# Optimization experiments

Measured on AMD Instinct MI355X. Metric: run time of the kernel, lower is better.

## Reference

```python
import math
import jax, jax.numpy as jnp
from jax import lax
import numpy as np

D_MODEL = 2048
BATCH = 32
SEQ = 256
DEPTH = 4
DEC_BATCH = 4
DEC_SEQ = 2048
PAST_LEN = 256

GRID_W = 64
WIN_R = 8
WIN_C = 16
N_HEADS_A = 16
HEAD_DIM_A = 64
W_A = N_HEADS_A * HEAD_DIM_A
Q_BLOCK = 128
N_HEADS_R = 16
HEAD_DIM_R = 64
W_R = N_HEADS_R * HEAD_DIM_R
LORA_W = 64
LORA_A = 64
LORA_G = 128
GN_EPS = 64e-5
W_C = 1024
POS_BANDS = 16
POS_EMB = 1 + 2 * POS_BANDS
FILTER_HIDDEN = 64
HY_TARGET = 1e-2
HY_FAST = 0.3
HY_SLOW = 1.5
D_FF = 4 * D_MODEL
N_MOD = 6
N_IN = 3 * W_A + 3 * W_R + 3 * W_C + 3 * D_MODEL
NORM_EPS = 1e-6
NEG_INF = -1e30


def rms_norm(x, g):
    xf = x.astype(jnp.float32)
    y = xf * lax.rsqrt(jnp.mean(xf * xf, -1, keepdims=True) + NORM_EPS)
    return (y * g.astype(jnp.float32)).astype(x.dtype)


def ada_modulation(cvec, w_mod, b_mod):
    m = jax.nn.silu(cvec) @ w_mod + b_mod
    return jnp.split(m[:, None, :], N_MOD, axis=-1)


def short_conv3(x, w, b):
    xp = jnp.pad(x, ((0, 0), (1, 1), (0, 0)))
    return xp[:, :-2] * w[0] + xp[:, 1:-1] * w[1] + xp[:, 2:] * w[2] + b


def attn_context(q, k, v):
    B, S, H, dh = q.shape
    nb = S // Q_BLOCK
    qb = jnp.moveaxis(q.reshape(B, nb, Q_BLOCK, H, dh), 1, 0)
    scale = HEAD_DIM_A ** -0.5

    def block(qi):
        s = jnp.einsum('bqhd,bkhd->bhqk', qi, k).astype(jnp.float32) * scale
        p = jax.nn.softmax(s, axis=-1).astype(v.dtype)
        return jnp.einsum('bhqk,bkhd->bqhd', p, v)

    o = lax.map(block, qb)
    return jnp.moveaxis(o, 0, 1).reshape(B, S, H * dh)


def na_indices(rows):
    wr = min(WIN_R, rows)
    r = np.arange(rows)
    r0 = np.clip(r - wr // 2, 0, rows - wr)
    key_rows = r0[:, None] + np.arange(wr)[None, :]
    dr = key_rows - r[:, None] + (WIN_R - 1)
    cq = np.arange(GRID_W)
    c0 = np.clip(cq - WIN_C // 2, 0, GRID_W - WIN_C)
    ck = np.arange(GRID_W)
    col_ok = (ck[None, :] >= c0[:, None]) & (ck[None, :] < c0[:, None] + WIN_C)
    dc = np.clip(ck[None, :] - cq[:, None], -(WIN_C - 1), WIN_C - 1) + (WIN_C - 1)
    mask = np.broadcast_to(col_ok[:, None, :], (GRID_W, wr, GRID_W)).reshape(GRID_W, wr * GRID_W)
    return wr, key_rows, dr, dc, mask


def attn_latent(q, k, v, k_ctx, v_ctx, rpb):
    B, L, H, dh = q.shape
    rows = L // GRID_W
    wr, key_rows, dr, dc, mask = na_indices(rows)
    nl = wr * GRID_W
    qg = q.reshape(B, rows, GRID_W, H, dh)
    kg = k.reshape(B, rows, GRID_W, H, dh)[:, key_rows].reshape(B, rows, nl, H, dh)
    vg = v.reshape(B, rows, GRID_W, H, dh)[:, key_rows].reshape(B, rows, nl, H, dh)
    scale = HEAD_DIM_A ** -0.5
    s_loc = jnp.einsum('brqhd,brkhd->bhrqk', qg, kg).astype(jnp.float32) * scale
    bias = rpb[:, dr[:, None, :, None], dc[None, :, None, :]]
    bias = bias.reshape(H, rows, GRID_W, nl).astype(jnp.float32)
    s_loc = jnp.where(mask, s_loc + bias[None], NEG_INF)
    s_ctx = jnp.einsum('brqhd,bkhd->bhrqk', qg, k_ctx).astype(jnp.float32) * scale
    p = jax.nn.softmax(jnp.concatenate([s_loc, s_ctx], -1), axis=-1).astype(v.dtype)
    o = (jnp.einsum('bhrqk,brkhd->brqhd', p[..., :nl], vg)
         + jnp.einsum('bhrqk,bkhd->brqhd', p[..., nl:], v_ctx))
    return o.reshape(B, L, H * dh)


def wkv_step(S, inp):
    r_t, w_t, k_t, v_t, kk_t, b_t = inp
    sa = jnp.einsum('behvk,behk->behv', S, -kk_t)
    S = S * w_t[..., None, :] + sa[..., None] * b_t[..., None, :] + v_t[..., None] * k_t[..., None, :]
    y = jnp.einsum('behvk,behk->behv', S, r_t)
    return S, y


def rwkv_branch(h, rkv, S0, lp):
    B, L, _ = h.shape
    f32 = jnp.float32
    heads = lambda t: t.reshape(t.shape[:-1] + (N_HEADS_R, HEAD_DIM_R))
    rkv = short_conv3(rkv, lp['wkv_conv_w'], lp['wkv_conv_b']).astype(f32)
    r, k, v = [heads(t) for t in jnp.split(rkv, 3, -1)]
    kk = k * heads(lp['wkv_k_k'].astype(f32))
    kk = kk * lax.rsqrt(jnp.sum(kk * kk, -1, keepdims=True) + 1e-12)
    lw = jnp.tanh(jnp.einsum('bld,edr->bler', h, lp['wkv_w1']).astype(f32))
    w_log = lp['wkv_w0'].astype(f32) + jnp.einsum('bler,erc->blec', lw, lp['wkv_w2'].astype(f32))
    decay = heads(jnp.exp(-jnp.exp(-jax.nn.softplus(-w_log) - 0.5)))
    la = jnp.einsum('bld,edr->bler', h, lp['wkv_a1']).astype(f32)
    a = heads(jax.nn.sigmoid(lp['wkv_a0'].astype(f32)
                             + jnp.einsum('bler,erc->blec', la, lp['wkv_a2'].astype(f32))))
    k_dir = k[:, :, None] * (1.0 + (a - 1.0) * heads(lp['wkv_k_a'].astype(f32)))
    kk_dir = jnp.broadcast_to(kk[:, :, None], a.shape)
    r_dir = jnp.broadcast_to(r[:, :, None], a.shape)
    v_dir = jnp.broadcast_to(v[:, :, None], a.shape)

    def orient(t):
        return jnp.stack([t[:, :, 0], jnp.flip(t[:, :, 1], 1)], 2)

    xs = tuple(jnp.moveaxis(orient(t), 1, 0)
               for t in (r_dir, decay, k_dir, v_dir, kk_dir, kk_dir * a))
    S_fin, ys = lax.scan(wkv_step, S0.astype(f32), xs)
    ys = jnp.moveaxis(ys, 0, 1)
    y = ys[:, :, 0] + jnp.flip(ys[:, :, 1], 1)
    mu = jnp.mean(y, -1, keepdims=True)
    var = jnp.mean(jnp.square(y - mu), -1, keepdims=True)
    yn = ((y - mu) * lax.rsqrt(var + GN_EPS)).reshape(B, L, W_R)
    yn = yn * lp['wkv_gn_g'].astype(f32) + lp['wkv_gn_b'].astype(f32)
    bonus = (jnp.sum(r * k * lp['wkv_r_k'].astype(f32), -1, keepdims=True) * v).reshape(B, L, W_R)
    g = (jax.nn.sigmoid(h @ lp['wkv_g1']) @ lp['wkv_g2']).astype(f32)
    return ((yn + bonus) * g).astype(h.dtype), S_fin


def hyena_pos_features(L):
    t = np.linspace(0.0, 1.0, L, dtype=np.float32)[:, None]
    w = 2.0 * np.pi * np.arange(L, dtype=np.float32)[:, None] / L
    f = np.linspace(1e-4, POS_BANDS - 1, POS_BANDS, dtype=np.float32)[None, :]
    z = np.concatenate([t, np.cos(f * w), -np.sin(f * w)], -1).astype(np.float32)
    dist = (np.abs(np.arange(L) - L // 2).astype(np.float32) / L)[:, None]
    deltas = np.abs(np.linspace(math.log(HY_TARGET) / HY_SLOW, math.log(HY_TARGET) / HY_FAST,
                                W_C, dtype=np.float32))[None, :]
    window = np.exp(-dist * deltas).astype(np.float32)
    return z, window


def hyena_branch(u, lp):
    B, L, _ = u.shape
    f32 = jnp.float32
    u = short_conv3(u, lp['hy_conv_w'], lp['hy_conv_b'])
    x0, x1, vv = jnp.split(u, 3, -1)
    z_pos, window = hyena_pos_features(L)
    freq = lp['hy_freq'].astype(f32)
    t = jnp.sin(freq * (z_pos @ lp['hy_f1'].astype(f32) + lp['hy_fb1'].astype(f32)))
    t = jnp.sin(freq * (t @ lp['hy_f2'].astype(f32) + lp['hy_fb2'].astype(f32)))
    filt = (t @ lp['hy_f3'].astype(f32)) * window
    filt = filt / (jnp.sum(jnp.abs(filt), 0, keepdims=True) + 1e-6)
    z = (vv * x1).astype(f32)
    n = 2 * L
    y = jnp.fft.irfft(jnp.fft.rfft(z, n=n, axis=1) * jnp.fft.rfft(filt, n=n, axis=0)[None],
                      n=n, axis=1)[:, L // 2: L // 2 + L]
    y = y + z * lp['hy_d'].astype(f32)
    return (x0.astype(f32) * y).astype(u.dtype)


def trunk_layer(x, cvec, lp, ctx_k=None, ctx_v=None, S0=None):
    B, L, _ = x.shape
    sh1, sc1, ga1, sh2, sc2, ga2 = ada_modulation(cvec, lp['w_mod'], lp['b_mod'])
    h = rms_norm(x, lp['ln1']) * (1.0 + sc1) + sh1
    proj = h @ lp['w_in']
    s1 = 3 * W_A
    s2 = s1 + 3 * W_R
    s3 = s2 + 3 * W_C
    qkv, rkv, hyu, gl = jnp.split(proj, [s1, s2, s3], -1)
    q, k, v = [t.reshape(B, L, N_HEADS_A, HEAD_DIM_A) for t in jnp.split(qkv, 3, -1)]
    if ctx_k is None:
        o_a = attn_context(q, k, v)
        S0 = jnp.zeros((B, 2, N_HEADS_R, HEAD_DIM_R, HEAD_DIM_R), jnp.float32)
    else:
        o_a = attn_latent(q, k, v, ctx_k, ctx_v, lp['rpb'])
    o_r, S_fin = rwkv_branch(h, rkv, S0, lp)
    o_c = hyena_branch(hyu, lp)
    g_a, g_r, g_c = jnp.split(jax.nn.sigmoid(gl), 3, -1)
    merged = g_a * (o_a @ lp['w_pa']) + g_r * (o_r @ lp['w_pr']) + g_c * (o_c @ lp['w_pc'])
    x = x + ga1 * (merged @ lp['w_out'])
    h2 = rms_norm(x, lp['ln2']) * (1.0 + sc2) + sh2
    f = jnp.square(jax.nn.relu(h2 @ lp['w_ff1'] + lp['b_ff1'])) @ lp['w_ff2'] + lp['b_ff2']
    x = x + ga2 * f
    return x, k, v, S_fin.astype(x.dtype)


def setup_inputs(seed: int = 0) -> dict:
    key = jax.random.key(seed)
    keys = iter(jax.random.split(key, 96))

    def nrm(shape, scale):
        return scale * jax.random.normal(next(keys), shape, jnp.float32)

    D = D_MODEL
    inp = {}
    inp['x_prompt'] = nrm((BATCH, SEQ, D), 1.0)
    inp['x_sample'] = nrm((DEC_BATCH, DEC_SEQ, D), 1.0)
    inp['cache_k'] = nrm((DEC_BATCH, DEPTH, PAST_LEN, N_HEADS_A, HEAD_DIM_A), 1.0)
    inp['cache_v'] = nrm((DEC_BATCH, DEPTH, PAST_LEN, N_HEADS_A, HEAD_DIM_A), 1.0)
    inp['state_wkv'] = nrm((DEC_BATCH, DEPTH, 2, N_HEADS_R, HEAD_DIM_R, HEAD_DIM_R), 0.5)
    inp['c'] = nrm((DEC_BATCH, D), 1.0)
    inp['c_ctx'] = nrm((D,), 1.0)
    inp['ln1_g'] = 1.0 + nrm((DEPTH, D), 0.01)
    inp['ln2_g'] = 1.0 + nrm((DEPTH, D), 0.01)
    inp['w_mod'] = nrm((DEPTH, D, N_MOD * D), 0.5 * D ** -0.5)
    inp['b_mod'] = nrm((DEPTH, N_MOD * D), 0.01)
    inp['w_in'] = nrm((DEPTH, D, N_IN), D ** -0.5)
    inp['rpb'] = nrm((DEPTH, N_HEADS_A, 2 * WIN_R - 1, 2 * WIN_C - 1), 0.1)
    inp['wkv_conv_w'] = nrm((DEPTH, 3, 3 * W_R), 0.5)
    inp['wkv_conv_b'] = nrm((DEPTH, 3 * W_R), 0.01)
    inp['wkv_w0'] = -1.0 + nrm((DEPTH, 2, W_R), 0.5)
    inp['wkv_w1'] = nrm((DEPTH, 2, D, LORA_W), D ** -0.5)
# ... rest of the reference not shown
```

## Files before the change

### kernel.hip

```cpp
#include <hip/hip_runtime.h>
#include <cstdio>
#include <cstdint>

#ifndef MK_MULTI
#define MK_MULTI 0
#endif

#define GAS __attribute__((address_space(1)))
#define LAS __attribute__((address_space(3)))
typedef unsigned short bf16;
typedef short bf16x8 __attribute__((ext_vector_type(8)));
typedef short s16x4 __attribute__((ext_vector_type(4)));
typedef float f32x4 __attribute__((ext_vector_type(4)));
typedef float f32x2 __attribute__((ext_vector_type(2)));
typedef float f32x16 __attribute__((ext_vector_type(16)));
typedef unsigned u32x4 __attribute__((ext_vector_type(4)));
typedef unsigned u32x2 __attribute__((ext_vector_type(2)));
typedef __bf16 bf16x2_t __attribute__((ext_vector_type(2)));

constexpr int D = 2048, DEPTH = 4, NPR = 8192  , M = 16384, DFF = 8192;
constexpr int NPROJ = 15872;
constexpr int COL_K = 1024, COL_V = 2048, COL_R = 3072, COL_X0 = 6144, COL_X1 = 7168, COL_VV = 8192, COL_GL = 9216, COL_LW = 15360, COL_G1A = 15488;
constexpr int L_P = 256, L_S = 2048;

// ... 514 lines not shown
    {   bf16* FS = (bf16*)(ws + WS_FS); bf16* FP = (bf16*)(ws + WS_FP);
        for (int i = gw * 64 + F.lane; i < DEPTH * 1024 * 72; i += NGW * 64) { const int row = i / 72, p = i % 72; const int m = p < 32 ? p : p - 32 + 32;
            FS[(size_t)row * LPS + (p < 32 ? p : L_S + p)] = 0; FP[(size_t)row * LPP + (p < 32 ? p : L_P + p)] = 0; (void)m; }
    }
}

__device__ __forceinline__ void prologue1(const Frame& F, const Args& a) {
    unsigned char* ws = WSP(F);
    const int gw = F.bid * 8 + F.wave, NGW = F.G * 8;
    {   const float* PART = (const float*)(ws + WS_Q); float* MOD = (float*)(ws + WS_MOD);
        for (int i = (F.bid * 8 + F.wave) * 64 + F.lane; i < DEPTH * 5 * 12288 / 4; i += F.G * 8 * 64) {
            const int l = i / (5 * 3072), j4 = (i % 3072) * 4;
            f32x4 s = *(const f32x4*)(INP(F, I_BMOD) + l * 12288 + j4);
#pragma unroll
            for (int ds = 0; ds < 8; ++ds) s += ((const f32x4*)PART)[(size_t)ds * (DEPTH * 5 * 3072) + i];
            ((f32x4*)MOD)[i] = s; }
    }
    const float* T2 = (const float*)(ws + WS_T2);
    float* FNORM = (float*)(ws + WS_CTL) + CW_FNORM;
    const int items_s = DEPTH * 16 * (L_S / 64), items_p = DEPTH * 16 * (L_P / 64);
    for (int it = gw; it < items_s + items_p; it += NGW) {
        int sel, l, cg, tc;
        if (it < items_s) { sel = 0; l = it / (16 * 32); cg = (it / 32) % 16; tc = it % 32; } else { const int r = it - items_s; sel = 1; l = r / (16 * 4); cg = (r / 4) % 16; tc = r % 4; }
        const int L = sel ? L_P : L_S, c = cg * 64 + F.lane;
        const float* f3 = INP(F, I_F3) + (size_t)l * 64 * 1024 + c;
        float w3[64];
#pragma unroll
        for (int j = 0; j < 64; ++j) w3[j] = f3[(size_t)j * 1024];
        const float delta = fabsf(-3.0701134573253946f + (float)c * ((-15.350567286626973f + 3.0701134573253946f) / 1023.0f));
        bf16* dst = sel ? (bf16*)(ws + WS_FP) + ((size_t)l * 1024 + c) * LPP : (bf16*)(ws + WS_FS) + ((size_t)l * 1024 + c) * LPS;
        float asum = 0.f;
        for (int tt = 0; tt < 64; ++tt) {
            const int t = tc * 64 + tt;
            const float tv = T2[(((size_t)l * 2 + sel) * L_S + t) * 64 + F.lane];
            float s = 0.f;
#pragma unroll
            for (int j = 0; j < 64; ++j) s += __int_as_float(__builtin_amdgcn_readlane(__float_as_int(tv), j)) * w3[j];
            const float dist = fabsf((float)(t - L / 2)) / (float)L;
            const float fv = s * __expf(-dist * delta);
            asum += fabsf(fv);
            dst[32 + (L - 1 - t)] = f2bf(fv);
        }
        atomicAdd(FNORM + ((size_t)l * 2 + sel) * 1024 + c, asum);
    }
}

__device__ __forceinline__ void norm_phase(const Frame& F, const float* xp, const float* xs, float* xcopy, const float* g, const float* mod, int i_sh, int i_sc, bf16* hout) {
    const int gw = F.bid * 8 + F.wave, NGW = F.G * 8;
    for (int row = gw; row < M; row += NGW) {
        const float* xr = row < NPR ? xp + (size_t)row * D : xs + (size_t)(row - NPR) * D;
        const float* mr = mod + (size_t)pg8::modrow(row) * 12288;
        f32x4 v[8]; float ss = 0.f;
#pragma unroll
        for (int j = 0; j < 8; ++j) { v[j] = ((const f32x4*)xr)[F.lane + 64 * j]; ss += (v[j][0] * v[j][0] + v[j][1] * v[j][1]) + (v[j][2] * v[j][2] + v[j][3] * v[j][3]); }
        const float rstd = 1.0f / sqrtf(wave_sum(ss) * (1.0f / D) + 1e-6f);
        if (xcopy) {
#pragma unroll
            for (int j = 0; j < 8; ++j) ((f32x4*)(xcopy + (size_t)row * D))[F.lane + 64 * j] = v[j]; }
#pragma unroll
        for (int j = 0; j < 8; ++j) {
            const f32x4 gg = ((const f32x4*)g)[F.lane + 64 * j], sc = ((const f32x4*)(mr + i_sc * D))[F.lane + 64 * j], sh = ((const f32x4*)(mr + i_sh * D))[F.lane + 64 * j];
            const f32x4 o = v[j] * rstd * gg * (1.0f + sc) + sh;
            ((u32x2*)(hout + (size_t)row * D))[F.lane + 64 * j] = (u32x2){cvtpk(o[0], o[1]), cvtpk(o[2], o[3])};
        }
    }
}
__device__ __forceinline__ void final_norm_phase(const Frame& F, float* x, const float* g) {
    const int gw = F.bid * 8 + F.wave, NGW = F.G * 8;
    for (int row = gw; row < M; row += NGW) {
        float* xr = x + (size_t)row * D;
        f32x4 v[8]; float ss = 0.f;
#pragma unroll
        for (int j = 0; j < 8; ++j) { v[j] = ((const f32x4*)xr)[F.lane + 64 * j]; ss += (v[j][0] * v[j][0] + v[j][1] * v[j][1]) + (v[j][2] * v[j][2] + v[j][3] * v[j][3]); }
        const float rstd = 1.0f / sqrtf(wave_sum(ss) * (1.0f / D) + 1e-6f);
#pragma unroll
        for (int j = 0; j < 8; ++j) { const f32x4 gg = ((const f32x4*)g)[F.lane + 64 * j]; ((f32x4*)xr)[F.lane + 64 * j] = v[j] * rstd * gg; }
    }
}

__device__ __forceinline__ s16x4 vtr(const LAS unsigned char* p) { return __builtin_bit_cast(s16x4, __builtin_amdgcn_ds_read_tr16_b64_v4i16((LAS s16x4*)p)); }

struct AttnState { float m, l; f32x16 o[2]; };

template <int NT, bool HASB, class KT, class VL, class BIAS>
__device__ __forceinline__ void attendN(AttnState& st, const bf16x8 (&qf)[4], const KT& ktp, size_t kstride, const LAS unsigned char* lds, const VL& vlo, const BIAS& bias, int lane) {
    const int r = lane & 31, h = lane >> 5;
    f32x16 s[NT];
#pragma unroll
    for (int kt = 0; kt < NT; ++kt) {
        const bf16* kp = ktp(kt) + (size_t)r * kstride + 8 * h;
        bf16x8 kf[4];
#pragma unroll
        for (int ks = 0; ks < 4; ++ks) kf[ks] = *(const bf16x8*)(kp + 16 * ks);
        f32x16 acc;
#pragma unroll
        for (int i = 0; i < 16; ++i) acc[i] = 0.f;
#pragma unroll
        for (int ks = 0; ks < 4; ++ks) acc = __builtin_amdgcn_mfma_f32_32x32x16_bf16(kf[ks], qf[ks], acc, 0, 0, 0);
        s[kt] = acc;
    }
    float gm = -3.0e38f;
#pragma unroll
    for (int kt = 0; kt < NT; ++kt)
#pragma unroll
        for (int i = 0; i < 16; ++i) {
            float v = s[kt][i] * 0.125f;
            if (HASB) v = bias(kt, (i & 3) + 8 * (i >> 2) + 4 * h, v);
            s[kt][i] = v; gm = fmaxf(gm, v);
        }
    gm = fmaxf(gm, xor32(gm, lane));
    const float mnew = fmaxf(st.m, gm);
    const float alpha = __expf(st.m - mnew);
    float ps = 0.f;
#pragma unroll
    for (int kt = 0; kt < NT; ++kt)
#pragma unroll
        for (int i = 0; i < 16; ++i) { const float p = __expf(s[kt][i] - mnew); s[kt][i] = p; ps += p; }
    st.l = st.l * alpha + ps; st.m = mnew;
#pragma unroll
    for (int i = 0; i < 16; ++i) { st.o[0][i] *= alpha; st.o[1][i] *= alpha; }
    const int i16 = lane & 15, tq = i16 >> 2, tp = i16 & 3, blk = (lane >> 4) & 1;
#pragma unroll
    for (int kt = 0; kt < NT; ++kt) {
        const LAS unsigned char* vb = lds + vlo(kt);
#pragma unroll
        for (int ss = 0; ss < 2; ++ss) {
            u32x4 pw; pw.x = cvtpk(s[kt][8 * ss + 0], s[kt][8 * ss + 1]); pw.y = cvtpk(s[kt][8 * ss + 2], s[kt][8 * ss + 3]); pw.z = cvtpk(s[kt][8 * ss + 4], s[kt][8 * ss + 5]); pw.w = cvtpk(s[kt][8 * ss + 6], s[kt][8 * ss + 7]);
            const bf16x8 pf = __builtin_bit_cast(bf16x8, pw);
#pragma unroll
            for (int dt = 0; dt < 2; ++dt) {
                const LAS unsigned char* p0 = vb + (16 * ss + 4 * h + tq) * 128 + (dt * 32 + 16 * blk + 4 * tp) * 2;
                const s16x4 lo = vtr(p0), hi = vtr(p0 + 8 * 128);
                const bf16x8 vf = __builtin_shufflevector(lo, hi, 0, 1, 2, 3, 4, 5, 6, 7);
                st.o[dt] = __builtin_amdgcn_mfma_f32_32x32x16_bf16(vf, pf, st.o[dt], 0, 0, 0);
            }
        }
    }
}

__device__ __forceinline__ void attn_store(const AttnState& st, bf16* orow  , int lane) {
    const int h = lane >> 5;
    const float lt = st.l + xor32(st.l, lane);
    const float inv = 1.0f / lt;
#pragma unroll
    for (int dt = 0; dt < 2; ++dt)
#pragma unroll
        for (int g = 0; g < 4; ++g) {
            const u32x2 w = (u32x2){cvtpk(st.o[dt][4 * g] * inv, st.o[dt][4 * g + 1] * inv), cvtpk(st.o[dt][4 * g + 2] * inv, st.o[dt][4 * g + 3] * inv)};
            *(u32x2*)(orow + dt * 32 + 8 * g + 4 * h) = w;
        }
}

__device__ __forceinline__ void attention_phase(const Frame& F, const Args& a, int layer) {
    unsigned char* ws = WSP(F);
    const bf16* proj = (const bf16*)(ws + WS_PROJ);
    bf16* oall = (bf16*)(ws + WS_OALL);
    const int lane = F.lane, w = F.wave, r = lane & 31, h = lane >> 5;
    LAS unsigned char* lds = F.lds;
    LAS float* rpbl = (LAS float*)(lds + 122880);
    for (int u = F.bid; u < 1024; u += F.G) {
        __syncthreads();
        if (u < 512) {
            const int b = u >> 4, hd = u & 15;
            const int tok0 = b * 256;
            for (int i = F.tid; i < 256 * 8; i += 512) { const int key = i >> 3, pc = i & 7;
                *(LAS u32x4*)(lds + key * 128 + pc * 16) = *(const u32x4*)(proj + (size_t)(tok0 + key) * NPROJ + COL_V + hd * 64 + pc * 8); }
            __syncthreads();
            bf16x8 qf[4];
            { const bf16* qp = proj + (size_t)(tok0 + 32 * w + r) * NPROJ + hd * 64 + 8 * h;
#pragma unroll
              for (int ks = 0; ks < 4; ++ks) qf[ks] = *(const bf16x8*)(qp + 16 * ks); }
            AttnState st; st.m = -3.0e38f; st.l = 0.f;
#pragma unroll
            for (int i = 0; i < 16; ++i) { st.o[0][i] = 0.f; st.o[1][i] = 0.f; }
            const bf16* kbase = proj + (size_t)tok0 * NPROJ + COL_K + hd * 64;
#pragma unroll 1
            for (int kg = 0; kg < 2; ++kg)
                attendN<4, false>(st, qf, [&](int kt) { return kbase + (size_t)((kg * 4 + kt) * 32) * NPROJ; }, (size_t)NPROJ, lds, [&](int kt) { return (kg * 4 + kt) * 4096; }, [&](int, int, float v) { return v; }, lane);
            attn_store(st, oall + (size_t)(tok0 + 32 * w + r) * 3072 + hd * 64, lane);
        } else {
            const int uu = u - 512, b = uu >> 7, hd = (uu >> 3) & 15, rg = uu & 7;
            const int tokb = NPR + b * 2048;
            int rlo = 4 * rg - 4; rlo = rlo < 0 ? 0 : (rlo > 24 ? 24 : rlo);
            int rhi0 = 4 * rg + 3 - 4; rhi0 = rhi0 < 0 ? 0 : (rhi0 > 24 ? 24 : rhi0); const int nr = rhi0 + 8 - rlo;
            for (int i = F.tid; i < nr * 64 * 8; i += 512) { const int key = i >> 3, pc = i & 7;
                *(LAS u32x4*)(lds + key * 128 + pc * 16) = *(const u32x4*)(proj + (size_t)(tokb + rlo * 64 + key) * NPROJ + COL_V + hd * 64 + pc * 8); }
            const bf16* cv = (const bf16*)(ws + WS_CV) + ((size_t)(b * 4 + layer) * 256) * 1024 + hd * 64;
            const bf16* ck = (const bf16*)(ws + WS_CK) + ((size_t)(b * 4 + layer) * 256) * 1024 + hd * 64;
            for (int i = F.tid; i < 256 * 8; i += 512) { const int key = i >> 3, pc = i & 7;
                *(LAS u32x4*)(lds + 90112 + key * 128 + pc * 16) = *(const u32x4*)(cv + (size_t)key * 1024 + pc * 8); }
            for (int i = F.tid; i < 465; i += 512) rpbl[i] = INP(F, I_RPB)[((size_t)layer * 16 + hd) * 465 + i];
            __syncthreads();
            const int qrow = 4 * rg + (w >> 1), qc = (w & 1) * 32 + r;
            int r0 = qrow - 4; r0 = r0 < 0 ? 0 : (r0 > 24 ? 24 : r0);
            int c0 = qc - 8; c0 = c0 < 0 ? 0 : (c0 > 48 ? 48 : c0);
            const int qtok = tokb + qrow * 64 + (w & 1) * 32 + r;
            bf16x8 qf[4];
            { const bf16* qp = proj + (size_t)qtok * NPROJ + hd * 64 + 8 * h;
#pragma unroll
              for (int ks = 0; ks < 4; ++ks) qf[ks] = *(const bf16x8*)(qp + 16 * ks); }
            AttnState st; st.m = -3.0e38f; st.l = 0.f;
#pragma unroll
            for (int i = 0; i < 16; ++i) { st.o[0][i] = 0.f; st.o[1][i] = 0.f; }
            const bf16* kloc = proj + (size_t)tokb * NPROJ + COL_K + hd * 64;
#pragma unroll 1
            for (int grp = 0; grp < 4; ++grp) {
                const int krb = r0 + 2 * grp;
                attendN<4, true>(st, qf, [&](int kt) { return kloc + (size_t)((krb + (kt >> 1)) * 64 + (kt & 1) * 32) * NPROJ; }, (size_t)NPROJ, lds,
                    [&](int kt) { return ((krb + (kt >> 1) - rlo) * 64 + (kt & 1) * 32) * 128; },
                    [&](int kt, int kin, float v) { const int kr = krb + (kt >> 1), kc = (kt & 1) * 32 + kin; const bool ok = (kc >= c0) && (kc < c0 + 16);
                        const int dr = kr - qrow + 7, dc = kc - qc + 15; const int idx = ok ? dr * 31 + dc : 0; return ok ? v + rpbl[idx] : -1.0e30f; }, lane);
            }
#pragma unroll 1
            for (int kg = 0; kg < 2; ++kg)
                attendN<4, false>(st, qf, [&](int kt) { return ck + (size_t)((kg * 4 + kt) * 32) * 1024; }, (size_t)1024, lds, [&](int kt) { return 90112 + (kg * 4 + kt) * 4096; }, [&](int, int, float v) { return v; }, lane);
            attn_store(st, oall + (size_t)qtok * 3072 + hd * 64, lane);
        }
    }
    __syncthreads();
}

__device__ __forceinline__ float row_sum16(float v) { v += DPPF(v, 0xB1); v += DPPF(v, 0x4E); v += DPPF(v, 0x141); v += DPPF(v, 0x140); return v; }
__device__ __forceinline__ f32x4 unpack4(u32x2 w) { return (f32x4){bflo(w.x), bfhi(w.x), bflo(w.y), bfhi(w.y)}; }
__device__ __forceinline__ u32x2 pack4(f32x4 v) { return (u32x2){cvtpk(v[0], v[1]), cvtpk(v[2], v[3])}; }
__device__ __forceinline__ void rwkv_tinv_unit(const Frame& F, int unit) {
    unsigned char* ws = WSP(F);
    const bf16* til = (const bf16*)(ws + WS_TIL);
    bf16* tinv = (bf16*)(ws + WS_TINV);
    int lane = lane_id(); asm volatile("" : "+v"(lane));
    const int r = lane & 31, h = lane >> 5;
    LAS float* Lw = (LAS float*)(F.lds + F.wave * 16384);
    {
        const int run = unit >> 5, e = (unit >> 4) & 1, hd = unit & 15;
        const size_t tok = (size_t)(run * 32 + (e ? 31 - r : r));
        const bf16* rowp = til + (tok * 16 + hd) * TILP + e * 256 + 8 * h;
        f32x16 acc;
#pragma unroll
        for (int i = 0; i < 16; ++i) acc[i] = 0.f;
        bf16x8 bfr[4], afr[4];
#pragma unroll
        for (int ks = 0; ks < 4; ++ks) { afr[ks] = *(const bf16x8*)(rowp + 16 * ks); bfr[ks] = *(const bf16x8*)(rowp + 64 + 16 * ks); }
#pragma unroll
        for (int ks = 0; ks < 4; ++ks) acc = __builtin_amdgcn_mfma_f32_32x32x16_bf16(bfr[ks], afr[ks], acc, 0, 0, 0);
#pragma unroll
        for (int g = 0; g < 4; ++g) { const int j0 = 8 * g + 4 * h; f32x4 v;
#pragma unroll
            for (int q = 0; q < 4; ++q) v[q] = (j0 + q < r) ? acc[4 * g + q] : 0.f;
            *(LAS f32x4*)(Lw + r * 36 + j0) = v; }
        LDS_WAIT(); asm volatile("" ::: "memory");
        float X[32];
#pragma unroll
        for (int i = 0; i < 32; ++i) {
            float s = (i == r) ? 1.f : 0.f;
#pragma unroll
            for (int jq = 0; jq < (i + 3) / 4; ++jq) { const f32x4 lv = *(const LAS f32x4*)(Lw + i * 36 + 4 * jq);
#pragma unroll
                for (int q = 0; q < 4; ++q) if (4 * jq + q < i) s += lv[q] * X[4 * jq + q]; }
            X[i] = s;
        }
        if (h == 0) { bf16* o = tinv + (size_t)unit * 1024 + r;
#pragma unroll
            for (int i = 0; i < 32; ++i) o[i * 32] = f2bf(X[i]); }
        LDS_WAIT(); asm volatile("" ::: "memory");
    }
}

__device__ __forceinline__ f32x4 exp4(f32x4 x) { return (f32x4){__expf(x[0]), __expf(x[1]), __expf(x[2]), __expf(x[3])}; }
__device__ __forceinline__ f32x4 rcp4(f32x4 x) { return (f32x4){__builtin_amdgcn_rcpf(x[0]), __builtin_amdgcn_rcpf(x[1]), __builtin_amdgcn_rcpf(x[2]), __builtin_amdgcn_rcpf(x[3])}; }
__device__ __forceinline__ void rwkv_prep_phase(const Frame& F, const Args& a, int layer) {
    unsigned char* ws = WSP(F);
    const bf16* proj = (const bf16*)(ws + WS_PROJ);
    const bf16* abuf = (const bf16*)(ws + WS_A);
    const bf16* logw = (const bf16*)(ws + WS_DEC);
    bf16* til = (bf16*)(ws + WS_TIL);
    float* bonus = (float*)(ws + WS_BONUS);
    float* wtb = (float*)(ws + WS_WTB);
    const float* cw = INP(F, I_CW) + (size_t)layer * 3 * 3072; const float* cb = INP(F, I_CB) + (size_t)layer * 3072;
    for (int item = F.wave * F.G + F.bid; item < 2048; item += 8 * F.G) {
        int lane = lane_id(); asm volatile("" : "+v"(lane));
        const int run = item >> 2, tok0 = run * 32, cg = item & 3, c4 = cg * 256 + 4 * lane, head = cg * 4 + (lane >> 4), hl = 4 * (lane & 15);
        const int t0 = tok0 < NPR ? (tok0 & 255) : ((tok0 - NPR) & 2047), L = tok0 < NPR ? L_P : L_S;
        const f32x4 kkw = *(const f32x4*)(INP(F, I_KK) + layer * 1024 + c4), kaw = *(const f32x4*)(INP(F, I_KA) + layer * 1024 + c4), rkw = *(const f32x4*)(INP(F, I_RK) + layer * 1024 + c4);
        f32x4 tot1 = (f32x4){0.f, 0.f, 0.f, 0.f};
#pragma unroll 1
        for (int q = 0; q < 4; ++q) { f32x4 t[8];
#pragma unroll
          for (int i = 0; i < 8; ++i) t[i] = unpack4(*(const u32x2*)(logw + ((size_t)(tok0 + 8 * q + i) * 2 + 1) * 1024 + c4));
#pragma unroll
          for (int i = 0; i < 8; ++i) tot1 += t[i]; }
        f32x4 pre0 = (f32x4){0.f, 0.f, 0.f, 0.f}, pre1 = pre0, e0prev = (f32x4){1.f, 1.f, 1.f, 1.f};
        const bf16* pbase = proj + (size_t)tok0 * NPROJ + COL_R + c4;
#pragma unroll 1
        for (int ch = 0; ch < 8; ++ch) {
            const float* cwp = cw; const float* cbp = cb; asm volatile("" : "+s"(cwp), "+s"(cbp));
            f32x4 w[3][3], bs[3];
#pragma unroll
            for (int s = 0; s < 3; ++s) { bs[s] = *(const f32x4*)(cbp + s * 1024 + c4);
#pragma unroll
// ... 166 lines not shown
                f32x4 wt[4];
#pragma unroll
                for (int g = 0; g < 4; ++g) wt[g] = *(const LAS f32x4*)(B + CS_WT + (32 * kt + 8 * g + 4 * h) * 4);
#pragma unroll
                for (int s = 0; s < 2; ++s) { ST[kt] = MFMA32(btF[kt][s], uF[s], ST[kt]); ST[kt] = MFMA32(ktF[kt][s], vvF[s], ST[kt]); }
#pragma unroll
                for (int i = 0; i < 16; ++i) ST[kt][i] *= wt[i >> 2][i & 3];
            }
        };
#pragma unroll 1
        for (int c2 = 0; c2 < NC; c2 += 2) { chunk(IC<0>{}, c2); chunk(IC<1>{}, c2 + 1); }
#undef CS_APERM
#undef CS_DMA
        if (!sample) { float* so = OUTP(F) + OUT_ST + ((((size_t)b * 4 + layer) * 2 + e) * 16 + hd) * 4096;
#pragma unroll
            for (int kt = 0; kt < 2; ++kt)
#pragma unroll
                for (int g = 0; g < 4; ++g) *(f32x4*)(so + (32 * vt + r) * 64 + 32 * kt + 8 * g + 4 * h) = (f32x4){ST[kt][4 * g], ST[kt][4 * g + 1], ST[kt][4 * g + 2], ST[kt][4 * g + 3]};
        }
    }
    asm volatile("s_waitcnt vmcnt(0)" ::: "memory");
}

__device__ __forceinline__ void rwkv_post_phase(const Frame& F, const Args& a, int layer) {
    unsigned char* ws = WSP(F);
    const float* Y = (const float*)(ws + WS_H);
    const bf16* til = (const bf16*)(ws + WS_TIL); const bf16* gbuf = (const bf16*)(ws + WS_G); const float* bonus = (const float*)(ws + WS_BONUS);
    bf16* oall = (bf16*)(ws + WS_OALL);
    const int lane = F.lane;
    for (int item = F.wave * F.G + F.bid; item < 2048; item += 8 * F.G) {
        const int tok0 = (item >> 2) * 32, cg = item & 3, c4 = cg * 256 + 4 * lane, head = cg * 4 + (lane >> 4), hl = 4 * (lane & 15);
        const f32x4 gng = *(const f32x4*)(INP(F, I_GNG) + layer * 1024 + c4), gnb = *(const f32x4*)(INP(F, I_GNB) + layer * 1024 + c4);
#pragma unroll 1
        for (int ch = 0; ch < 4; ++ch) {
            f32x4 y0[8], y1[8]; u32x2 vw[8], gw[8]; float bn[8];
#pragma unroll
            for (int i = 0; i < 8; ++i) { const size_t tok = (size_t)(tok0 + ch * 8 + i);
                y0[i] = *(const f32x4*)(Y + tok * 1024 + c4); y1[i] = *(const f32x4*)(Y + ((size_t)M + tok) * 1024 + c4);
                vw[i] = *(const u32x2*)(til + (tok * 16 + head) * TILP + 512 + hl); gw[i] = *(const u32x2*)(gbuf + tok * 1024 + c4); bn[i] = bonus[tok * 16 + head]; }
#pragma unroll
            for (int i = 0; i < 8; ++i) { const size_t tok = (size_t)(tok0 + ch * 8 + i);
                const f32x4 y = y0[i] + y1[i];
                const float mu = row_sum16((y[0] + y[1]) + (y[2] + y[3])) * (1.0f / 64.0f);
                const f32x4 dd = y - mu;
                const float var = row_sum16((dd[0] * dd[0] + dd[1] * dd[1]) + (dd[2] * dd[2] + dd[3] * dd[3])) * (1.0f / 64.0f);
                const f32x4 yn = dd * (1.0f / sqrtf(var + 64e-5f)) * gng + gnb;
                const f32x4 o = (yn + bn[i] * unpack4(vw[i])) * unpack4(gw[i]);
                *(u32x2*)(oall + tok * 3072 + 1024 + c4) = pack4(o);
            }
        }
    }
}

__device__ __forceinline__ void hyena_prep_phase(const Frame& F, const Args& a, int layer) {
    unsigned char* ws = WSP(F);
    const bf16* proj = (const bf16*)(ws + WS_PROJ);
    bf16* zT = (bf16*)(ws + WS_ZT);
    const float* cw = INP(F, I_HCW) + (size_t)layer * 3 * 3072; const float* cb = INP(F, I_HCB) + (size_t)layer * 3072;
    const int gw = F.bid * 8 + F.wave, NGW = F.G * 8, lane = F.lane, tsub = lane >> 4, cq = lane & 15;
    LAS bf16* tl = (LAS bf16*)(F.lds + F.wave * 16384);
    for (int it = gw; it < 256 * 16; it += NGW) {
        const int tt0 = (it >> 4) * 64, c0 = (it & 15) * 64, c4 = c0 + 4 * cq;
        const int t0 = tt0 < NPR ? (tt0 & 255) : ((tt0 - NPR) & 2047), L = tt0 < NPR ? L_P : L_S;
        f32x4 w1[3], w2[3];
#pragma unroll
        for (int tp = 0; tp < 3; ++tp) { w1[tp] = *(const f32x4*)(cw + tp * 3072 + 1024 + c4); w2[tp] = *(const f32x4*)(cw + tp * 3072 + 2048 + c4); }
        const f32x4 b1 = *(const f32x4*)(cb + 1024 + c4), b2 = *(const f32x4*)(cb + 2048 + c4);
        const bf16* px = proj + (size_t)tt0 * NPROJ + COL_X1 + c4;
#pragma unroll 1
        for (int hf = 0; hf < 2; ++hf) {
            u32x2 xr[8][3], vr[8][3];
#pragma unroll
            for (int i = 0; i < 8; ++i) { const int tt = 4 * (hf * 8 + i) + tsub;
#pragma unroll
                for (int d = 0; d < 3; ++d) { const int t = t0 + tt + d - 1; const bool ok = (t >= 0) && (t < L); const bf16* p = px + (long)(tt + d - 1) * NPROJ;
                    xr[i][d] = ok ? *(const u32x2*)p : (u32x2){0u, 0u}; vr[i][d] = ok ? *(const u32x2*)(p + 1024) : (u32x2){0u, 0u}; } }
#pragma unroll
            for (int i = 0; i < 8; ++i) { const int tt = 4 * (hf * 8 + i) + tsub;
                const f32x4 x1c = unpack4(xr[i][0]) * w1[0] + unpack4(xr[i][1]) * w1[1] + unpack4(xr[i][2]) * w1[2] + b1;
                const f32x4 vvc = unpack4(vr[i][0]) * w2[0] + unpack4(vr[i][1]) * w2[1] + unpack4(vr[i][2]) * w2[2] + b2;
                *(LAS u32x2*)(tl + tt * 68 + 4 * cq) = pack4(x1c * vvc); }
        }
        LDS_WAIT(); asm volatile("" ::: "memory");
#pragma unroll 16
        for (int cc = 0; cc < 64; ++cc) zT[(size_t)(c0 + cc) * M + tt0 + lane] = tl[lane * 68 + cc];
        LDS_WAIT(); asm volatile("" ::: "memory");
    }
}

__device__ __forceinline__ void hyena_conv_phase(const Frame& F, const Args& a, int layer) {
    unsigned char* ws = WSP(F);
    bf16* zT = (bf16*)(ws + WS_ZT);
    const float* FNORM = (const float*)(ws + WS_CTL) + CW_FNORM;
    const int lane = F.lane, w = F.wave, r = lane & 31, h = lane >> 5;
    LAS unsigned char* lds = F.lds;
    for (int u = F.bid; u < 2048; u += F.G) {
        const bool sample = u < 1024; const int c = u & 1023;
        const int L = sample ? L_S : L_P, LP = sample ? LPS : LPP, FCS = LP * 2;
        const int ZROW = (L + 448) * 2, ZOFF = 2 * FCS;
        const int NB = sample ? 4 : 32, tokb = sample ? NPR : 0;
        const bf16* fsrc = sample ? (const bf16*)(ws + WS_FS) + ((size_t)layer * 1024 + c) * LPS : (const bf16*)(ws + WS_FP) + ((size_t)layer * 1024 + c) * LPP;
        __syncthreads();
        for (int i = F.tid; i < LP / 8; i += 512) *(LAS u32x4*)(lds + i * 16) = *(const u32x4*)(fsrc + i * 8);
        for (int i = F.tid; i < LP; i += 512) *(LAS bf16*)(lds + FCS + i * 2) = (i + 1 < LP) ? fsrc[i + 1] : (bf16)0;
        { const int cpr = L / 8;
          for (int i = F.tid; i < NB * cpr; i += 512) { const int b = i / cpr, q = i - b * cpr;
              *(LAS u32x4*)(lds + ZOFF + b * ZROW + 448 + q * 16) = *(const u32x4*)(zT + (size_t)c * M + tokb + b * L + q * 8); }
          if (sample) for (int i = F.tid; i < NB * 56; i += 512) { const int b = i / 56, q = i - b * 56;
              *(LAS u32x4*)(lds + ZOFF + b * ZROW + (q < 28 ? q * 16 : 448 + L * 2 + (q - 28) * 16)) = (u32x4){0u, 0u, 0u, 0u}; } }
        __syncthreads();
        const int nbl = sample ? 2 : 5;
        const int I0 = sample ? 8 * w : w;
        const int b = r & (NB - 1), I = I0 + (r >> nbl);
        int dlo = (sample ? I0 - 63 : I0 - 7), dhi = (sample ? I0 + 7 : I0);
        const int dmax = L / 64;
        dlo = dlo < -dmax ? -dmax : dlo; dhi = dhi > dmax ? dmax : dhi;
        f32x16 acc;
#pragma unroll
        for (int i = 0; i < 16; ++i) acc[i] = 0.f;
        const LAS unsigned char* zb = lds + ZOFF + b * ZROW + (224 + 8 * h) * 2;
#pragma unroll 2
        for (int d = dlo; d <= dhi; ++d) {
#pragma unroll
            for (int ks = 0; ks < 2; ++ks) {
                const int st = (L / 2 - 1) - 32 * d - r + 16 * ks + 8 * h + 32;
                const int par = st & 1;
                const LAS unsigned* ap = (const LAS unsigned*)(lds + par * FCS + (st - par) * 2);
                const u32x4 aw = (u32x4){ap[0], ap[1], ap[2], ap[3]};
                const bf16x8 af = __builtin_bit_cast(bf16x8, aw);
                const bf16x8 bfr = *(const LAS bf16x8*)(zb + (32 * (I - d) + 16 * ks) * 2);
                acc = __builtin_amdgcn_mfma_f32_32x32x16_bf16(af, bfr, acc, 0, 0, 0);
            }
        }
        const float inv = 1.0f / (FNORM[((size_t)layer * 2 + (sample ? 0 : 1)) * 1024 + c] + 1e-6f);
        const float dco = INP(F, I_HD)[layer * 1024 + c];
        __syncthreads();
#pragma unroll
        for (int g = 0; g < 4; ++g) {
            const int t = 32 * I + 8 * g + 4 * h;
            const LAS bf16* zp = (const LAS bf16*)(lds + ZOFF + b * ZROW + (224 + t) * 2);
            float o[4];
#pragma unroll
            for (int j = 0; j < 4; ++j) o[j] = acc[4 * g + j] * inv + bf2f(zp[j]) * dco;
            *(u32x2*)(zT + (size_t)c * M + tokb + b * L + t) = (u32x2){cvtpk(o[0], o[1]), cvtpk(o[2], o[3])};
        }
    }
    __syncthreads();
}

__device__ __forceinline__ void hyena_post_phase(const Frame& F, const Args& a, int layer, LAS bf16* tl, int gw, int NGW) {
    unsigned char* ws = WSP(F);
    const bf16* proj = (const bf16*)(ws + WS_PROJ);
    const bf16* yT = (const bf16*)(ws + WS_ZT);
    bf16* oall = (bf16*)(ws + WS_OALL);
    const float* cw = INP(F, I_HCW) + (size_t)layer * 3 * 3072; const float* cb = INP(F, I_HCB) + (size_t)layer * 3072;
    const int lane = F.lane, tsub = lane >> 4, cq = lane & 15;
    for (int it = gw; it < 256 * 16; it += NGW) {
        const int tt0 = (it >> 4) * 64, c0 = (it & 15) * 64, c4 = c0 + 4 * cq;
        const int t0 = tt0 < NPR ? (tt0 & 255) : ((tt0 - NPR) & 2047), L = tt0 < NPR ? L_P : L_S;
#pragma unroll 1
        for (int q = 0; q < 4; ++q) { bf16 tmp[16];
#pragma unroll
            for (int j = 0; j < 16; ++j) tmp[j] = yT[(size_t)(c0 + q * 16 + j) * M + tt0 + lane];
#pragma unroll
            for (int j = 0; j < 16; ++j) tl[(q * 16 + j) * 68 + lane] = tmp[j]; }
        LDS_WAIT(); asm volatile("" ::: "memory");
        f32x4 w0[3];
#pragma unroll
        for (int tp = 0; tp < 3; ++tp) w0[tp] = *(const f32x4*)(cw + tp * 3072 + c4);
        const f32x4 b0 = *(const f32x4*)(cb + c4);
        const bf16* px = proj + (size_t)tt0 * NPROJ + COL_X0 + c4;
#pragma unroll 1
        for (int hf = 0; hf < 2; ++hf) {
            u32x2 xr[8][3];
#pragma unroll
            for (int i = 0; i < 8; ++i) { const int tt = 4 * (hf * 8 + i) + tsub;
#pragma unroll
                for (int d = 0; d < 3; ++d) { const int t = t0 + tt + d - 1; const bool ok = (t >= 0) && (t < L); xr[i][d] = ok ? *(const u32x2*)(px + (long)(tt + d - 1) * NPROJ) : (u32x2){0u, 0u}; } }
#pragma unroll
            for (int i = 0; i < 8; ++i) { const int tt = 4 * (hf * 8 + i) + tsub;
                const f32x4 x0c = unpack4(xr[i][0]) * w0[0] + unpack4(xr[i][1]) * w0[1] + unpack4(xr[i][2]) * w0[2] + b0;
                const f32x4 yv = (f32x4){bf2f(tl[(4 * cq + 0) * 68 + tt]), bf2f(tl[(4 * cq + 1) * 68 + tt]), bf2f(tl[(4 * cq + 2) * 68 + tt]), bf2f(tl[(4 * cq + 3) * 68 + tt])};
                *(u32x2*)(oall + (size_t)(tt0 + tt) * 3072 + 2048 + c4) = pack4(x0c * yv); }
        }
        LDS_WAIT(); asm volatile("" ::: "memory");
    }
}

constexpr int NPL = 11, PH_LAYER0 = 2, PH_FINAL = PH_LAYER0 + DEPTH * NPL, N_PHASES = PH_FINAL + 1;

__global__ void __launch_bounds__(512, 2) mega(Args args) {
    extern __shared__ __attribute__((aligned(16))) unsigned char lds_raw[];
    Frame F;
    F.lds = (LAS unsigned char*)lds_raw;
    F.tid = threadIdx.x; F.lane = F.tid & 63; F.wave = __builtin_amdgcn_readfirstlane(F.tid >> 6);
    F.G = gridDim.x; F.bid = blockIdx.x;
    for (int u = F.tid; u < (LDS_BYTES - LDSCTL_OFF) / 4; u += 512) ((LAS unsigned*)(F.lds + LDSCTL_OFF))[u] = 0u;
    __syncthreads();
    if (F.tid < 48) { const unsigned long long p = F.tid < 46 ? (unsigned long long)args.in[F.tid] : (F.tid == 46 ? (unsigned long long)args.out : (unsigned long long)args.ws);
        ((LAS unsigned*)(F.lds + LDS_ARGT))[2 * F.tid] = (unsigned)p; ((LAS unsigned*)(F.lds + LDS_ARGT))[2 * F.tid + 1] = (unsigned)(p >> 32); }
    __syncthreads();
    unsigned char* ws = WSP(F);
    unsigned* ctl = (unsigned*)(ws + WS_CTL);
    int lo = args.ph_lo, hi = args.ph_hi;
    const bool single = (hi - lo) > 1;
    XcdBarrier bar; bar.bar = ctl + CW_BAR; bar.x = 0; bar.st = (volatile LAS unsigned*)(F.lds + LDSCTL_OFF + 64); bar.wave = F.wave;
    if (single) bar = xcd_barrier_post(ctl + CW_BAR, (volatile LAS unsigned*)(F.lds + LDSCTL_OFF + 64), F.wave);
#ifndef MK_EN
#define MK_EN 0xFFFFFF
#endif
#define IN(k) (lo <= (k) && (k) < hi)
#define EN(b) ((MK_EN >> (b)) & 1)
#ifndef MK_DUP
#define MK_DUP -1
#endif
#define REPS(k) ((MK_DUP == (k)) ? 2 : 1)
#define FRESH() do { F.lane = lane_id(); asm volatile("" : "+v"(F.lane), "+s"(F.bid), "+s"(F.wave), "+s"(F.G)); F.tid = F.wave * 64 + F.lane; } while (0)
#define SEAM(k) do { if (IN(k) && IN((k) + 1)) xcd_barrier(bar); } while (0)

    if (EN(20) && IN(0)) { FRESH(); prologue0(F, args); SEAM(0); }
    if (EN(21) && IN(1)) { FRESH(); prologue1(F, args); SEAM(1); }

    bf16* Hb = (bf16*)(ws + WS_H); bf16* proj = (bf16*)(ws + WS_PROJ); bf16* oall = (bf16*)(ws + WS_OALL);
    float* x = OUTP(F);
#pragma unroll 1
    for (int l = 0; l < DEPTH; ++l) {
        const int pb = PH_LAYER0 + l * NPL;
        asm volatile("" : "+s"(lo), "+s"(hi));
        const float* mod = (const float*)(ws + WS_MOD) + (size_t)l * 5 * 12288;
        if (EN(0) && IN(pb + 0)) { FRESH();
            norm_phase(F, l == 0 ? INP(F, I_XP) : x, l == 0 ? INP(F, I_XS) : x + (size_t)NPR * D, l == 0 ? x : nullptr, INP(F, I_LN1) + l * D, mod, 0, 1, Hb);
            SEAM(pb + 0);
        }
        if (EN(1) && IN(pb + 1)) { FRESH();
            pg8::Gemm g{Hb, (const bf16*)(ws + WS_WIN) + (size_t)l * NPROJ * D, D, D, D, 0, 0, 0};
            pg8::Order S; S.init(M, NPROJ, F.G, F.bid, 1);
            pg8::EpiProj E{proj, x + OUT_CK, x + OUT_CV, l};
            pg8::gemm_phase(F.lds, g, S, E, F.wave);
            SEAM(pb + 1);
        }
        if (EN(2) && IN(pb + 2)) { FRESH();
            {   pg8::Gemm g{proj + COL_LW, (const bf16*)(ws + WS_W2T) + (size_t)l * 5120 * 128, NPROJ, 128, 128, 0, 128, 4};
                pg8::Order5 S; S.init(M, F.G, F.bid);
                pg8::EpiLora2 E{(bf16*)(ws + WS_DEC), (bf16*)(ws + WS_A), (bf16*)(ws + WS_G), INP(F, I_W0) + l * 2048, INP(F, I_A0) + l * 2048};
                pg8::gemm_phase(F.lds, g, S, E, F.wave); }
            FRESH(); attention_phase(F, args, l);
            FRESH(); hyena_prep_phase(F, args, l);
            SEAM(pb + 2);
// ... 66 lines not shown
```

Before: 12.85 ms.

## Prefetch next attention key tile during softmax and vectorise hyena transposes

Attention is restructured into 64-key steps, where the next tile's K fragments are loaded into registers while the current tile's softmax and PV product run. This hides global-load latency, and the sample path merges its local-window and cached-context loops into one prefetched sequence. Separately, the hyena transpose write-out and read-in now use 16-byte vector global accesses instead of scalar 2-byte ones. The cost is extra registers for the double-buffered K fragments, which may lower occupancy.

```diff
diff --git a/kernel.hip b/kernel.hip
--- a/kernel.hip
+++ b/kernel.hip
@@ -620,23 +620,28 @@
 
 struct AttnState { float m, l; f32x16 o[2]; };
 
-template <int NT, bool HASB, class KT, class VL, class BIAS>
-__device__ __forceinline__ void attendN(AttnState& st, const bf16x8 (&qf)[4], const KT& ktp, size_t kstride, const LAS unsigned char* lds, const VL& vlo, const BIAS& bias, int lane) {
-    const int r = lane & 31, h = lane >> 5;
+__device__ __forceinline__ void attn_loadk(bf16x8 (&kf)[2][4], const bf16* kbase, size_t kstride, int lane) {
+    const bf16* kp = kbase + (size_t)(lane & 31) * kstride + 8 * (lane >> 5);
+#pragma unroll
+    for (int kt = 0; kt < 2; ++kt)
+#pragma unroll
+        for (int ks = 0; ks < 4; ++ks) kf[kt][ks] = *(const bf16x8*)(kp + (size_t)(32 * kt) * kstride + 16 * ks);
+}
+template <bool HASB, class BIAS>
+__device__ __forceinline__ void attend64(AttnState& st, const bf16x8 (&qf)[4], bf16x8 (&kf)[2][4], const bf16* knext, size_t knstride, const LAS unsigned char* vb, const BIAS& bias, int lane) {
+    constexpr int NT = 2;
+    const int h = lane >> 5;
     f32x16 s[NT];
 #pragma unroll
     for (int kt = 0; kt < NT; ++kt) {
-        const bf16* kp = ktp(kt) + (size_t)r * kstride + 8 * h;
-        bf16x8 kf[4];
-#pragma unroll
-        for (int ks = 0; ks < 4; ++ks) kf[ks] = *(const bf16x8*)(kp + 16 * ks);
         f32x16 acc;
 #pragma unroll
         for (int i = 0; i < 16; ++i) acc[i] = 0.f;
 #pragma unroll
-        for (int ks = 0; ks < 4; ++ks) acc = __builtin_amdgcn_mfma_f32_32x32x16_bf16(kf[ks], qf[ks], acc, 0, 0, 0);
+        for (int ks = 0; ks < 4; ++ks) acc = __builtin_amdgcn_mfma_f32_32x32x16_bf16(kf[kt][ks], qf[ks], acc, 0, 0, 0);
         s[kt] = acc;
     }
+    if (knext) attn_loadk(kf, knext, knstride, lane);
     float gm = -3.0e38f;
 #pragma unroll
     for (int kt = 0; kt < NT; ++kt)
@@ -660,14 +665,13 @@
     const int i16 = lane & 15, tq = i16 >> 2, tp = i16 & 3, blk = (lane >> 4) & 1;
 #pragma unroll
     for (int kt = 0; kt < NT; ++kt) {
-        const LAS unsigned char* vb = lds + vlo(kt);
 #pragma unroll
         for (int ss = 0; ss < 2; ++ss) {
             u32x4 pw; pw.x = cvtpk(s[kt][8 * ss + 0], s[kt][8 * ss + 1]); pw.y = cvtpk(s[kt][8 * ss + 2], s[kt][8 * ss + 3]); pw.z = cvtpk(s[kt][8 * ss + 4], s[kt][8 * ss + 5]); pw.w = cvtpk(s[kt][8 * ss + 6], s[kt][8 * ss + 7]);
             const bf16x8 pf = __builtin_bit_cast(bf16x8, pw);
 #pragma unroll
             for (int dt = 0; dt < 2; ++dt) {
-                const LAS unsigned char* p0 = vb + (16 * ss + 4 * h + tq) * 128 + (dt * 32 + 16 * blk + 4 * tp) * 2;
+                const LAS unsigned char* p0 = vb + kt * 4096 + (16 * ss + 4 * h + tq) * 128 + (dt * 32 + 16 * blk + 4 * tp) * 2;
                 const s16x4 lo = vtr(p0), hi = vtr(p0 + 8 * 128);
                 const bf16x8 vf = __builtin_shufflevector(lo, hi, 0, 1, 2, 3, 4, 5, 6, 7);
                 st.o[dt] = __builtin_amdgcn_mfma_f32_32x32x16_bf16(vf, pf, st.o[dt], 0, 0, 0);
@@ -712,9 +716,11 @@
 #pragma unroll
             for (int i = 0; i < 16; ++i) { st.o[0][i] = 0.f; st.o[1][i] = 0.f; }
             const bf16* kbase = proj + (size_t)tok0 * NPROJ + COL_K + hd * 64;
+            bf16x8 kf[2][4];
+            attn_loadk(kf, kbase, (size_t)NPROJ, lane);
 #pragma unroll 1
-            for (int kg = 0; kg < 2; ++kg)
-                attendN<4, false>(st, qf, [&](int kt) { return kbase + (size_t)((kg * 4 + kt) * 32) * NPROJ; }, (size_t)NPROJ, lds, [&](int kt) { return (kg * 4 + kt) * 4096; }, [&](int, int, float v) { return v; }, lane);
+            for (int kg = 0; kg < 4; ++kg)
+                attend64<false>(st, qf, kf, kg < 3 ? kbase + (size_t)(64 * (kg + 1)) * NPROJ : nullptr, (size_t)NPROJ, lds + kg * 8192, [&](int, int, float v) { return v; }, lane);
             attn_store(st, oall + (size_t)(tok0 + 32 * w + r) * 3072 + hd * 64, lane);
         } else {
             const int uu = u - 512, b = uu >> 7, hd = (uu >> 3) & 15, rg = uu & 7;
@@ -741,17 +747,18 @@
 #pragma unroll
             for (int i = 0; i < 16; ++i) { st.o[0][i] = 0.f; st.o[1][i] = 0.f; }
             const bf16* kloc = proj + (size_t)tokb * NPROJ + COL_K + hd * 64;
+            bf16x8 kf[2][4];
+            attn_loadk(kf, kloc + (size_t)(r0 * 64) * NPROJ, (size_t)NPROJ, lane);
 #pragma unroll 1
-            for (int grp = 0; grp < 4; ++grp) {
-                const int krb = r0 + 2 * grp;
-                attendN<4, true>(st, qf, [&](int kt) { return kloc + (size_t)((krb + (kt >> 1)) * 64 + (kt & 1) * 32) * NPROJ; }, (size_t)NPROJ, lds,
-                    [&](int kt) { return ((krb + (kt >> 1) - rlo) * 64 + (kt & 1) * 32) * 128; },
-                    [&](int kt, int kin, float v) { const int kr = krb + (kt >> 1), kc = (kt & 1) * 32 + kin; const bool ok = (kc >= c0) && (kc < c0 + 16);
-                        const int dr = kr - qrow + 7, dc = kc - qc + 15; const int idx = ok ? dr * 31 + dc : 0; return ok ? v + rpbl[idx] : -1.0e30f; }, lane);
+            for (int grp = 0; grp < 12; ++grp) {
+                const bf16* knext = grp < 7 ? kloc + (size_t)((r0 + grp + 1) * 64) * NPROJ : (grp < 11 ? ck + (size_t)((grp - 7) * 64) * 1024 : nullptr);
+                const size_t knstride = grp < 7 ? (size_t)NPROJ : (size_t)1024;
+                if (grp < 8) { const int kr = r0 + grp;
+                    attend64<true>(st, qf, kf, knext, knstride, lds + ((kr - rlo) * 64) * 128,
+                        [&](int kt, int kin, float v) { const int kc = kt * 32 + kin; const bool ok = (kc >= c0) && (kc < c0 + 16);
+                            const int dr = kr - qrow + 7, dc = kc - qc + 15; const int idx = ok ? dr * 31 + dc : 0; return ok ? v + rpbl[idx] : -1.0e30f; }, lane);
+                } else attend64<false>(st, qf, kf, knext, knstride, lds + 90112 + (grp - 8) * 8192, [&](int, int, float v) { return v; }, lane);
             }
-#pragma unroll 1
-            for (int kg = 0; kg < 2; ++kg)
-                attendN<4, false>(st, qf, [&](int kt) { return ck + (size_t)((kg * 4 + kt) * 32) * 1024; }, (size_t)1024, lds, [&](int kt) { return 90112 + (kg * 4 + kt) * 4096; }, [&](int, int, float v) { return v; }, lane);
             attn_store(st, oall + (size_t)qtok * 3072 + hd * 64, lane);
         }
     }
@@ -1084,8 +1091,10 @@
                 *(LAS u32x2*)(tl + tt * 68 + 4 * cq) = pack4(x1c * vvc); }
         }
         LDS_WAIT(); asm volatile("" ::: "memory");
-#pragma unroll 16
-        for (int cc = 0; cc < 64; ++cc) zT[(size_t)(c0 + cc) * M + tt0 + lane] = tl[lane * 68 + cc];
+#pragma unroll
+        for (int j = 0; j < 8; ++j) { const int id = lane + 64 * j, ch = id >> 3, tg = id & 7; const LAS bf16* s = tl + (8 * tg) * 68 + ch;
+            u32x4 o; o.x = (unsigned)s[0] | ((unsigned)s[68] << 16); o.y = (unsigned)s[2 * 68] | ((unsigned)s[3 * 68] << 16); o.z = (unsigned)s[4 * 68] | ((unsigned)s[5 * 68] << 16); o.w = (unsigned)s[6 * 68] | ((unsigned)s[7 * 68] << 16);
+            *(u32x4*)(zT + (size_t)(c0 + ch) * M + tt0 + 8 * tg) = o; }
         LDS_WAIT(); asm volatile("" ::: "memory");
     }
 }
@@ -1160,12 +1169,12 @@
     for (int it = gw; it < 256 * 16; it += NGW) {
         const int tt0 = (it >> 4) * 64, c0 = (it & 15) * 64, c4 = c0 + 4 * cq;
         const int t0 = tt0 < NPR ? (tt0 & 255) : ((tt0 - NPR) & 2047), L = tt0 < NPR ? L_P : L_S;
-#pragma unroll 1
-        for (int q = 0; q < 4; ++q) { bf16 tmp[16];
-#pragma unroll
-            for (int j = 0; j < 16; ++j) tmp[j] = yT[(size_t)(c0 + q * 16 + j) * M + tt0 + lane];
-#pragma unroll
-            for (int j = 0; j < 16; ++j) tl[(q * 16 + j) * 68 + lane] = tmp[j]; }
+        {   u32x4 tmp[8];
+#pragma unroll
+            for (int j = 0; j < 8; ++j) { const int id = lane + 64 * j, ch = id >> 3, tg = id & 7; tmp[j] = *(const u32x4*)(yT + (size_t)(c0 + ch) * M + tt0 + 8 * tg); }
+#pragma unroll
+            for (int j = 0; j < 8; ++j) { const int id = lane + 64 * j, ch = id >> 3, tg = id & 7; LAS unsigned* d = (LAS unsigned*)(tl + ch * 68 + 8 * tg);
+                d[0] = tmp[j].x; d[1] = tmp[j].y; d[2] = tmp[j].z; d[3] = tmp[j].w; } }
         LDS_WAIT(); asm volatile("" ::: "memory");
         f32x4 w0[3];
 #pragma unroll
```

Result: no change. 12.71 ms (-1.1%).
